# Kernel tuning notes

Hardware: AMD Instinct MI355X
Metric: run time of the kernel (lower is better)

Reference implementation:

```python
"""Four-layer hybrid post-norm decoder trunk (interleaved token mixers, macaron SwiGLU, DeepNorm).

Layer i uses token mixer (i mod 3): 0 = DSA sparse attention with a lightweight token indexer
and gathered top-k keys, 1 = FoX forgetting attention, 2 = DeepSeek-V3-style multi-head latent
attention. Every layer is: half-step SwiGLU FFN -> token mixer -> half-step SwiGLU FFN, each
sub-layer wrapped as x <- LayerNorm(ALPHA * x + sublayer(x)).

Inputs : x (BATCH, SEQ, D_MODEL) float32 plus the learned parameters built in setup_inputs().
Output : (BATCH, SEQ, D_MODEL) float32.
"""
import jax, jax.numpy as jnp
from jax import lax

D_MODEL = 1024
BATCH = 8
SEQ = 4096
DEPTH = 4

N_MIXERS = 3
HEAD_DIM = 64
N_HEADS = D_MODEL // HEAD_DIM
MIX_WIDTH = N_HEADS * HEAD_DIM
ROT_DIM = HEAD_DIM // 4
ROPE_THETA = 500000.0
Q_BLOCK = 128
IDX_HEADS = 8
IDX_DIM = 64
IDX_ROT = IDX_DIM // 4
TOPK_MAX = 256
DSA_BLOCK = 32
FOX_HEADS = N_HEADS
MLA_HEADS = N_HEADS
MLA_NOPE = 64
MLA_ROPE = 32
MLA_V = 64
Q_LORA = 384
KV_LORA = 256
D_FF = 2816
ALPHA = (2.0 * DEPTH) ** 0.25
BETA = (8.0 * DEPTH) ** -0.25
LN_EPS = 1e-5
RMS_EPS = 1e-6
N_DSA = (DEPTH + 2) // 3
N_FOX = (DEPTH + 1) // 3
N_MLA = DEPTH // 3
DSA_IN = 3 * MIX_WIDTH + IDX_HEADS * IDX_DIM + IDX_DIM + IDX_HEADS
FOX_IN = 3 * MIX_WIDTH + FOX_HEADS
MLA_IN = Q_LORA + KV_LORA + MLA_ROPE


def layer_norm(x, g, b):
    xf = x.astype(jnp.float32)
    mu = jnp.mean(xf, axis=-1, keepdims=True)
    var = jnp.mean(jnp.square(xf - mu), axis=-1, keepdims=True)
    return ((xf - mu) * lax.rsqrt(var + LN_EPS) * g.astype(jnp.float32) + b.astype(jnp.float32)).astype(x.dtype)


def rms_norm(x, g):
    xf = x.astype(jnp.float32)
    ms = jnp.mean(jnp.square(xf), axis=-1, keepdims=True)
    return (xf * lax.rsqrt(ms + RMS_EPS) * g.astype(jnp.float32)).astype(x.dtype)


def rope_tables(seq_len, dim):
    inv = ROPE_THETA ** (-jnp.arange(0, dim, 2, dtype=jnp.float32) / dim)
    ang = jnp.arange(seq_len, dtype=jnp.float32)[:, None] * inv[None, :]
    return jnp.cos(ang), jnp.sin(ang)


def apply_rope(x, cos, sin):
    half = x.shape[-1] // 2
    x1, x2 = x[..., :half], x[..., half:]
    c = cos[None, :, None, :].astype(x.dtype)
    s = sin[None, :, None, :].astype(x.dtype)
    return jnp.concatenate([x1 * c - x2 * s, x1 * s + x2 * c], axis=-1)


def partial_rope(x, cos, sin, rot):
    return jnp.concatenate([apply_rope(x[..., :rot], cos, sin), x[..., rot:]], axis=-1)


def swiglu(x, w13, w2):
    gate, up = jnp.split(x @ w13, 2, axis=-1)
    return (jax.nn.silu(gate) * up) @ w2


def causal_block_attention(q, k, v, scale, cum=None):
    """Causal softmax attention swept over 128-query blocks against the visible key prefix.
    q, k: (B, S, H, dk); v: (B, S, H, dv); cum: optional (B, H, S) cumulative log-forget."""
    S = q.shape[1]
    outs = []
    for i in range(S // Q_BLOCK):
        lo, hi = i * Q_BLOCK, (i + 1) * Q_BLOCK
        s = jnp.einsum('bqhd,bkhd->bhqk', q[:, lo:hi], k[:, :hi]).astype(jnp.float32) * scale
        if cum is not None:
            s = s + cum[:, :, lo:hi, None] - cum[:, :, None, :hi]
        mask = jnp.arange(lo, hi)[:, None] >= jnp.arange(hi)[None, :]
        p = jax.nn.softmax(jnp.where(mask, s, -jnp.inf), axis=-1).astype(v.dtype)
        outs.append(jnp.einsum('bhqk,bkhd->bqhd', p, v[:, :hi]))
    return jnp.concatenate(outs, axis=1)


def dsa_mixer(x, w_in, w_out, cos_p, sin_p):
    """DSA: indexer I[t,s] = sum_h w[t,h] relu(q_idx[t,h].k_idx[s]); keep top-k causal keys,
    gather them and run multi-head softmax attention (partial rotary) over the gathered set."""
    B, S, _ = x.shape
    d = MIX_WIDTH
    di = IDX_HEADS * IDX_DIM
    q, k, v, qi, ki, wi = jnp.split(x @ w_in, [d, 2 * d, 3 * d, 3 * d + di, 3 * d + di + IDX_DIM], axis=-1)
    q = partial_rope(q.reshape(B, S, N_HEADS, HEAD_DIM), cos_p, sin_p, ROT_DIM)
    k = partial_rope(k.reshape(B, S, N_HEADS, HEAD_DIM), cos_p, sin_p, ROT_DIM)
    v = v.reshape(B, S, N_HEADS, HEAD_DIM)
    qi = partial_rope(qi.reshape(B, S, IDX_HEADS, IDX_DIM), cos_p, sin_p, IDX_ROT)
    ki = partial_rope(ki.reshape(B, S, 1, IDX_DIM), cos_p, sin_p, IDX_ROT)[:, :, 0]
    wi = wi.astype(jnp.float32) * (IDX_HEADS ** -0.5)
    topk = min(TOPK_MAX, S // 4)
    scale = HEAD_DIM ** -0.5
    key_pos = jnp.arange(S)

    def block(i):
        lo = i * DSA_BLOCK
        t = lo + jnp.arange(DSA_BLOCK)
        qb = lax.dynamic_slice_in_dim(q, lo, DSA_BLOCK, axis=1)
        qib = lax.dynamic_slice_in_dim(qi, lo, DSA_BLOCK, axis=1)
        wib = lax.dynamic_slice_in_dim(wi, lo, DSA_BLOCK, axis=1)
        dots = jnp.einsum('bqhd,bkd->bqhk', qib, ki).astype(jnp.float32) * (IDX_DIM ** -0.5)
        idx_score = jnp.einsum('bqh,bqhk->bqk', wib, jax.nn.relu(dots))
        idx_score = jnp.where(t[:, None] >= key_pos[None, :], idx_score, -jnp.inf)
        _, sel = lax.top_k(idx_score, topk)
        ks = jax.vmap(lambda kk, ii: kk[ii])(k, sel)
        vs = jax.vmap(lambda vv, ii: vv[ii])(v, sel)
        logits = jnp.einsum('bqhd,bqkhd->bhqk', qb, ks).astype(jnp.float32) * scale
        valid = sel <= t[None, :, None]
        p = jax.nn.softmax(jnp.where(valid[:, None], logits, -jnp.inf), axis=-1).astype(v.dtype)
        return jnp.einsum('bhqk,bqkhd->bqhd', p, vs)

    out = lax.map(block, jnp.arange(S // DSA_BLOCK))
    out = jnp.transpose(out, (1, 0, 2, 3, 4)).reshape(B, S, d)
    return out @ w_out


def fox_mixer(x, w_in, b_f, w_out):
    """FoX forgetting attention: per-head forget gates f_j = sigmoid(w_f.x_j + b_f), logits carry
    the cumulative log-forget bias; no rotary in these heads."""
    B, S, _ = x.shape
    d = MIX_WIDTH
    q, k, v, f = jnp.split(x @ w_in, [d, 2 * d, 3 * d], axis=-1)
    q = q.reshape(B, S, FOX_HEADS, HEAD_DIM)
    k = k.reshape(B, S, FOX_HEADS, HEAD_DIM)
    v = v.reshape(B, S, FOX_HEADS, HEAD_DIM)
    log_f = jax.nn.log_sigmoid(f.astype(jnp.float32) + b_f.astype(jnp.float32))
    cum = jnp.transpose(jnp.cumsum(log_f, axis=1), (0, 2, 1))
    o = causal_block_attention(q, k, v, HEAD_DIM ** -0.5, cum)
    return o.reshape(B, S, d) @ w_out


def mla_mixer(x, w_dqkv, q_norm_g, w_uq, kv_norm_g, w_ukv, w_out, cos_m, sin_m):
    """Multi-head latent attention: low-rank q and kv latents (RMS-normed), per-head up-projection,
    decoupled rotary query parts and a single shared rotary key."""
    B, S, _ = x.shape
    cq, ckv, k_rope = jnp.split(x @ w_dqkv, [Q_LORA, Q_LORA + KV_LORA], axis=-1)
    q = (rms_norm(cq, q_norm_g) @ w_uq).reshape(B, S, MLA_HEADS, MLA_NOPE + MLA_ROPE)
    q_nope, q_rope = q[..., :MLA_NOPE], apply_rope(q[..., MLA_NOPE:], cos_m, sin_m)
    kv = (rms_norm(ckv, kv_norm_g) @ w_ukv).reshape(B, S, MLA_HEADS, MLA_NOPE + MLA_V)
    k_nope, v = kv[..., :MLA_NOPE], kv[..., MLA_NOPE:]
    k_rope = apply_rope(k_rope[:, :, None, :], cos_m, sin_m)
    q = jnp.concatenate([q_nope, q_rope], axis=-1)
    k = jnp.concatenate([k_nope, jnp.broadcast_to(k_rope, (B, S, MLA_HEADS, MLA_ROPE))], axis=-1)
    o = causal_block_attention(q, k, v, (MLA_NOPE + MLA_ROPE) ** -0.5)
    return o.reshape(B, S, MLA_HEADS * MLA_V) @ w_out


def setup_inputs(seed: int = 0) -> dict:
    key = jax.random.key(seed)
    ks = jax.random.split(key, 20)
    nrm = lambda k, shape, fan_in, s=1.0: jax.random.normal(k, shape, jnp.float32) * (fan_in ** -0.5) * s
    x = jax.random.normal(ks[0], (BATCH, SEQ, D_MODEL), jnp.float32)
    ffn1_w13 = nrm(ks[1], (DEPTH, D_MODEL, 2 * D_FF), D_MODEL)
    ffn1_w2 = nrm(ks[2], (DEPTH, D_FF, D_MODEL), D_FF, BETA)
    ffn2_w13 = nrm(ks[3], (DEPTH, D_MODEL, 2 * D_FF), D_MODEL)
    ffn2_w2 = nrm(ks[4], (DEPTH, D_FF, D_MODEL), D_FF, BETA)
    ln_g = 1.0 + 0.02 * jax.random.normal(ks[5], (DEPTH, 3, D_MODEL), jnp.float32)
    ln_b = 0.02 * jax.random.normal(ks[6], (DEPTH, 3, D_MODEL), jnp.float32)
    w_out = nrm(ks[7], (DEPTH, MIX_WIDTH, D_MODEL), MIX_WIDTH, BETA)
    dsa_w_in = nrm(ks[8], (N_DSA, D_MODEL, DSA_IN), D_MODEL)
    fox_w_in = nrm(ks[9], (N_FOX, D_MODEL, FOX_IN), D_MODEL)
    fox_b_f = (jnp.broadcast_to(jnp.linspace(1.0, 6.0, FOX_HEADS, dtype=jnp.float32), (N_FOX, FOX_HEADS))
               + 0.1 * jax.random.normal(ks[10], (N_FOX, FOX_HEADS), jnp.float32))
    mla_w_dqkv = nrm(ks[11], (N_MLA, D_MODEL, MLA_IN), D_MODEL)
    mla_q_norm_g = 1.0 + 0.02 * jax.random.normal(ks[12], (N_MLA, Q_LORA), jnp.float32)
    mla_w_uq = nrm(ks[13], (N_MLA, Q_LORA, MLA_HEADS * (MLA_NOPE + MLA_ROPE)), Q_LORA)
    mla_kv_norm_g = 1.0 + 0.02 * jax.random.normal(ks[14], (N_MLA, KV_LORA), jnp.float32)
    mla_w_ukv = nrm(ks[15], (N_MLA, KV_LORA, MLA_HEADS * (MLA_NOPE + MLA_V)), KV_LORA)
    return {"x": x, "ffn1_w13": ffn1_w13, "ffn1_w2": ffn1_w2, "ffn2_w13": ffn2_w13, "ffn2_w2": ffn2_w2,
            "ln_g": ln_g, "ln_b": ln_b, "w_out": w_out, "dsa_w_in": dsa_w_in, "fox_w_in": fox_w_in,
            "fox_b_f": fox_b_f, "mla_w_dqkv": mla_w_dqkv, "mla_q_norm_g": mla_q_norm_g,
            "mla_w_uq": mla_w_uq, "mla_kv_norm_g": mla_kv_norm_g, "mla_w_ukv": mla_w_ukv}


def reference(x, ffn1_w13, ffn1_w2, ffn2_w13, ffn2_w2, ln_g, ln_b, w_out, dsa_w_in, fox_w_in,
              fox_b_f, mla_w_dqkv, mla_q_norm_g, mla_w_uq, mla_kv_norm_g, mla_w_ukv):
    S = x.shape[1]
    cos_p, sin_p = rope_tables(S, ROT_DIM)
    cos_m, sin_m = rope_tables(S, MLA_ROPE)
    for i in range(DEPTH):
        x = layer_norm(ALPHA * x + 0.5 * swiglu(x, ffn1_w13[i], ffn1_w2[i]), ln_g[i, 0], ln_b[i, 0])
        kind, j = i % N_MIXERS, i // N_MIXERS
        if kind == 0:
            y = dsa_mixer(x, dsa_w_in[j], w_out[i], cos_p, sin_p)
        elif kind == 1:
            y = fox_mixer(x, fox_w_in[j], fox_b_f[j], w_out[i])
        else:
            y = mla_mixer(x, mla_w_dqkv[j], mla_q_norm_g[j], mla_w_uq[j], mla_kv_norm_g[j],
                          mla_w_ukv[j], w_out[i], cos_m, sin_m)
        x = layer_norm(ALPHA * x + y, ln_g[i, 1], ln_b[i, 1])
        x = layer_norm(ALPHA * x + 0.5 * swiglu(x, ffn2_w13[i], ffn2_w2[i]), ln_g[i, 2], ln_b[i, 2])
    return x
```

## Files before the change

### kernel.hip

```cpp
#include <hip/hip_runtime.h>
#include <hip/hip_cooperative_groups.h>
#include <cstdio>
#include <cstdint>
namespace cg = cooperative_groups;
#ifndef MK_MULTI
#define MK_MULTI 0
#endif
typedef __bf16 bf2_t __attribute__((ext_vector_type(2)));
typedef float f32x2_t __attribute__((ext_vector_type(2)));
__device__ __forceinline__ unsigned pk_bf16(float lo, float hi) { f32x2_t v = {lo, hi}; return __builtin_bit_cast(unsigned, __builtin_convertvector(v, bf2_t)); }
__device__ __forceinline__ float bf_lo(unsigned w) { return __uint_as_float(w << 16); }
__device__ __forceinline__ float bf_hi(unsigned w) { return __uint_as_float(w & 0xffff0000u); }
#define LOG2E 1.4426950408889634f
namespace pg8 {
#define PG8_LAS __attribute__((address_space(3)))
typedef unsigned short bf16_t;
typedef short bf16x8 __attribute__((ext_vector_type(8)));
typedef float f32x4 __attribute__((ext_vector_type(4)));
typedef unsigned u32x4 __attribute__((ext_vector_type(4)));
constexpr int BM = 256, BK = 64, HALF = 128, HTB = HALF * BK * 2  , STAGE_BYTES = 8 * HTB, NXCD = 8, WGM = 8;

__host__ __device__ __forceinline__ int lds_byte(int r, int c) { const int st = (r >> 4) * 2 + (c >> 5), rr = r & 15, cc = c & 31, ob = rr * 64 + cc * 2; return st * 1024 + (ob ^ (((ob >> 9) & 1) << 5)); }
__host__ __device__ __forceinline__ void stage_rc(int b, int& R, int& C) { const int st = b / 1024, sb = b % 1024, swz = sb ^ (((sb >> 9) & 1) << 5); R = (st >> 1) * 16 + swz / 64; C = (st & 1) * 32 + (swz % 64) / 2; }
__host__ __device__ __forceinline__ int perm32(int rho) { const int n = rho >> 4, i = rho & 15; return 8 * (i >> 2) + 4 * n + (i & 3); }
// ... 251 lines not shown
typedef float f32x16 __attribute__((ext_vector_type(16)));
typedef unsigned u32x2 __attribute__((ext_vector_type(2)));
constexpr int M_TOK = 32768, DM = 1024, SEQ = 4096, FFD = 2816;
constexpr size_t KiB = 1024, MiB = 1024 * 1024;
constexpr size_t WS_CSP = 1 * MiB, WS_CSM = 1 * MiB + 256 * KiB;
constexpr size_t WS_W = 2 * MiB, W_LSTRIDE = 35 * MiB;
constexpr size_t W13_OFF0 = 0, W2_OFF0 = 11 * MiB, W13_OFF1 = 16 * MiB + 512 * KiB, W2_OFF1 = 27 * MiB + 512 * KiB, WOUT_OFF = 33 * MiB;
constexpr size_t WS_WDSA = 142 * MiB, WDSA_STRIDE = 7 * MiB + 512 * KiB, WS_WFOX = 157 * MiB, WS_WDQKV = 163 * MiB + 512 * KiB, WS_WUQ = 165 * MiB, WS_WUKV = 166 * MiB + 128 * KiB;
constexpr size_t WS_XB = 168 * MiB, WS_BIG = 232 * MiB, WS_EXT = 424 * MiB;
constexpr int LDS_BYTES = 147456;
constexpr float ALPHA_DN = 1.681792830507429f;

__device__ __forceinline__ float wave_sum(float v) {
#pragma unroll
    for (int o = 1; o < 64; o <<= 1) v += __shfl_xor(v, o);
    return v;
}
#define LDS_WAIT() asm volatile("s_waitcnt lgkmcnt(0)" ::: "memory")

struct Params { const float* in[16]; float* out; unsigned char* ws; int ph_lo, ph_hi; };

__device__ __forceinline__ int srccol(int mode, int n, int Nsrc) {
    if (mode == 0) return n < Nsrc ? n : -1;
    if (mode == 1) { const int t = n >> 8, r = n & 255; return r < 128 ? t * 128 + r : 2816 + t * 128 + (r - 128); }
    if (mode == 2) {
        if (n >= 3656) return -1;
        if (n < 2048 || (n >= 3072 && n < 3648)) { const int j = n & 63; if (j < 16) return (n - j) + ((j & 1) ? 8 + (j >> 1) : (j >> 1)); }
        return n;
    }
    if (mode == 4) {
        if (n < 1024) return (n >> 6) * 96 + (n & 63);
        const int r = n - 1024, h = r >> 5, jj = r & 31; return h * 96 + 64 + ((jj & 1) ? 16 + (jj >> 1) : (jj >> 1));
    }
    if (n < 1024) return (n >> 6) * 128 + (n & 63);
    { const int r = n - 1024; return (r >> 6) * 128 + 64 + (r & 63); }
}
__device__ __forceinline__ void transpose_item(const float* W, int K, int Nsrc, bf16_t* WT, int mode, const float* gain, LAS float* scr, int item, int nblk, int lane) {
    const int kb = item / nblk, nb = item % nblk, k0 = 64 * kb, n0 = 32 * nb;
    const int sc = srccol(mode, n0 + (lane & 31), Nsrc);
#pragma unroll 8
    for (int i = 0; i < 32; ++i) { const int kk = 2 * i + (lane >> 5); float v = 0.f;
        if (sc >= 0) { v = W[(size_t)(k0 + kk) * Nsrc + sc]; if (gain) v *= gain[k0 + kk]; }
        scr[kk * 33 + (lane & 31)] = v; }
    LDS_WAIT(); asm volatile("" ::: "memory");
    const int c = lane & 7;
#pragma unroll
    for (int j = 0; j < 4; ++j) { const int n = (lane >> 3) + 8 * j; const LAS float* s = scr + (8 * c) * 33 + n;
        u32x4 o; o.x = pk_bf16(s[0 * 33], s[1 * 33]); o.y = pk_bf16(s[2 * 33], s[3 * 33]); o.z = pk_bf16(s[4 * 33], s[5 * 33]); o.w = pk_bf16(s[6 * 33], s[7 * 33]);
        *(u32x4*)(WT + (size_t)(n0 + n) * K + k0 + 8 * c) = o; }
    LDS_WAIT(); asm volatile("" ::: "memory");
}
__device__ __forceinline__ void prologue_phase(LAS unsigned char* lds, const Params& p, int G, int bid) {
    const int tid = opaque_tid(), lane = tid & 63, wid = __builtin_amdgcn_readfirstlane(tid >> 6);
    LAS float* scr = (LAS float*)(lds + wid * 8448);
    const int gw = bid * 8 + wid, NGW = G * 8;
    unsigned char* ws = p.ws;
    for (int j = 0; j < 26; ++j) {
        const float* W; const float* gain = nullptr; bf16_t* WT; int K = 1024, Nsrc, Npad, mode = 0;
        if (j < 16) { const int L = j >> 2, w = j & 3; unsigned char* lb = ws + WS_W + (size_t)L * W_LSTRIDE;
            if (w == 0) { W = p.in[1] + (size_t)L * 1024 * 5632; Nsrc = 5632; Npad = 5632; mode = 1; WT = (bf16_t*)(lb + W13_OFF0); }
            else if (w == 1) { W = p.in[2] + (size_t)L * 2816 * 1024; K = 2816; Nsrc = 1024; Npad = 1024; WT = (bf16_t*)(lb + W2_OFF0); }
            else if (w == 2) { W = p.in[3] + (size_t)L * 1024 * 5632; Nsrc = 5632; Npad = 5632; mode = 1; WT = (bf16_t*)(lb + W13_OFF1); }
            else { W = p.in[4] + (size_t)L * 2816 * 1024; K = 2816; Nsrc = 1024; Npad = 1024; WT = (bf16_t*)(lb + W2_OFF1); } }
        else if (j < 20) { const int L = j - 16; W = p.in[7] + (size_t)L * 1024 * 1024; Nsrc = 1024; Npad = 1024; WT = (bf16_t*)(ws + WS_W + (size_t)L * W_LSTRIDE + WOUT_OFF); }
        else if (j < 22) { W = p.in[8] + (size_t)(j - 20) * 1024 * 3656; Nsrc = 3656; Npad = 3840; mode = 2; WT = (bf16_t*)(ws + WS_WDSA + (size_t)(j - 20) * WDSA_STRIDE); }
        else if (j == 22) { W = p.in[9]; Nsrc = 3088; Npad = 3328; WT = (bf16_t*)(ws + WS_WFOX); }
        else if (j == 23) { W = p.in[11]; Nsrc = 672; Npad = 768; WT = (bf16_t*)(ws + WS_WDQKV); }
        else if (j == 24) { W = p.in[13]; K = 384; Nsrc = 1536; Npad = 1536; mode = 4; gain = p.in[12]; WT = (bf16_t*)(ws + WS_WUQ); }
        else { W = p.in[15]; K = 256; Nsrc = 2048; Npad = 2048; mode = 5; gain = p.in[14]; WT = (bf16_t*)(ws + WS_WUKV); }
        const int nblk = Npad / 32, nitems = (K / 64) * nblk;
        for (int it = gw; it < nitems; it += NGW) transpose_item(W, K, Nsrc, WT, mode, gain, scr, it, nblk, lane);
    }
    { const f32x4* x4 = (const f32x4*)p.in[0]; f32x4* o4 = (f32x4*)p.out; u32x2* xb = (u32x2*)(ws + WS_XB);
      const int nth = G * 512;
      for (int i = bid * 512 + tid; i < M_TOK * DM / 4; i += nth) { const f32x4 v = x4[i]; o4[i] = v; u32x2 w; w.x = pk_bf16(v[0], v[1]); w.y = pk_bf16(v[2], v[3]); xb[i] = w; } }
    { float* csp = (float*)(ws + WS_CSP); float* csm = (float*)(ws + WS_CSM); const int nth = G * 512;
      for (int i = bid * 512 + tid; i < 32768 + 65536; i += nth) {
          int t, d; float inv; float* dst;
          if (i < 32768) { t = i >> 3; d = i & 7; inv = powf(500000.0f, -(float)d * 0.125f); dst = csp + (size_t)i * 2; }
          else { const int i2 = i - 32768; t = i2 >> 4; d = i2 & 15; inv = powf(500000.0f, -(float)d * 0.0625f); dst = csm + (size_t)i2 * 2; }
          const float ang = (float)t * inv; dst[0] = cosf(ang); dst[1] = sinf(ang); } }
}

__device__ __forceinline__ void ln_phase(float* X, bf16_t* XB, const float* g, const float* b, int G, int bid) {
    const int tid = opaque_tid(), lane = tid & 63, wid = __builtin_amdgcn_readfirstlane(tid >> 6);
    const int gw = bid * 8 + wid, NGW = G * 8;
    f32x4 gv[4], bv[4];
#pragma unroll
    for (int j = 0; j < 4; ++j) { gv[j] = ((const f32x4*)g)[lane + 64 * j]; bv[j] = ((const f32x4*)b)[lane + 64 * j]; }
    for (int row = gw; row < M_TOK; row += NGW) {
        f32x4* xr = (f32x4*)(X + (size_t)row * DM) + lane;
        f32x4 v[4]; float s = 0.f;
#pragma unroll
        for (int j = 0; j < 4; ++j) { v[j] = xr[64 * j]; s += (v[j][0] + v[j][1]) + (v[j][2] + v[j][3]); }
        const float mean = wave_sum(s) * (1.f / DM); float s2 = 0.f;
#pragma unroll
        for (int j = 0; j < 4; ++j) { v[j] = v[j] - mean; s2 += (v[j][0] * v[j][0] + v[j][1] * v[j][1]) + (v[j][2] * v[j][2] + v[j][3] * v[j][3]); }
        const float rstd = 1.f / sqrtf(wave_sum(s2) * (1.f / DM) + 1e-5f);
        u32x2* o8 = (u32x2*)(XB + (size_t)row * DM) + lane;
#pragma unroll
        for (int j = 0; j < 4; ++j) { const f32x4 y = v[j] * rstd * gv[j] + bv[j]; xr[64 * j] = y; u32x2 w; w.x = pk_bf16(y[0], y[1]); w.y = pk_bf16(y[2], y[3]); o8[64 * j] = w; }
    }
}

__device__ __forceinline__ void fox_scan_phase(LAS unsigned char* lds, const float* LF, float* CUM, int G, int bid) {
    const int tid = opaque_tid(), lane = tid & 63, wid = tid >> 6;
    LAS float* wt = (LAS float*)lds;
    for (int seq = bid; seq < 128; seq += G) {
        const int b = seq >> 4, h = seq & 15;
        float v[8]; float run = 0.f;
#pragma unroll
        for (int e = 0; e < 8; ++e) { run += LF[((size_t)b * SEQ + tid * 8 + e) * 16 + h]; v[e] = run; }
        float x = run;
#pragma unroll
        for (int o = 1; o < 64; o <<= 1) { const float y = __shfl_up(x, o); if (lane >= o) x += y; }
        if (lane == 63) wt[wid] = x;
        __syncthreads();
        float off = x - run;
        for (int w = 0; w < wid; ++w) off += wt[w];
        float* dst = CUM + (size_t)seq * SEQ + tid * 8;
        f32x4 o0 = {v[0] + off, v[1] + off, v[2] + off, v[3] + off}, o1 = {v[4] + off, v[5] + off, v[6] + off, v[7] + off};
        *(f32x4*)dst = o0; *(f32x4*)(dst + 4) = o1;
        __syncthreads();
    }
}

__device__ __forceinline__ void mla_norm_phase(const bf16_t* C, bf16_t* CQN, bf16_t* CKVN, bf16_t* KR, const float* csm, int G, int bid) {
    const int tid = opaque_tid(), lane = tid & 63, wid = __builtin_amdgcn_readfirstlane(tid >> 6);
    const int gw = bid * 8 + wid, NGW = G * 8;
    for (int row = gw; row < M_TOK; row += NGW) {
        const bf16_t* c = C + (size_t)row * 768;
        float q[8]; float s1 = 0.f;
        if (lane < 48) { const u32x4 r = *(const u32x4*)(c + lane * 8);
            q[0] = bf_lo(r.x); q[1] = bf_hi(r.x); q[2] = bf_lo(r.y); q[3] = bf_hi(r.y); q[4] = bf_lo(r.z); q[5] = bf_hi(r.z); q[6] = bf_lo(r.w); q[7] = bf_hi(r.w);
#pragma unroll
            for (int e = 0; e < 8; ++e) s1 += q[e] * q[e]; }
        else {
#pragma unroll
            for (int e = 0; e < 8; ++e) q[e] = 0.f; }
        const float rq = 1.0f / sqrtf(wave_sum(s1) * (1.f / 384.f) + 1e-6f);
        const u32x2 r2 = *(const u32x2*)(c + 384 + lane * 4);
        float k0 = bf_lo(r2.x), k1 = bf_hi(r2.x), k2 = bf_lo(r2.y), k3 = bf_hi(r2.y);
        const float rk = 1.0f / sqrtf(wave_sum(k0 * k0 + k1 * k1 + k2 * k2 + k3 * k3) * (1.f / 256.f) + 1e-6f);
        if (lane < 48) { u32x4 w; w.x = pk_bf16(q[0] * rq, q[1] * rq); w.y = pk_bf16(q[2] * rq, q[3] * rq); w.z = pk_bf16(q[4] * rq, q[5] * rq); w.w = pk_bf16(q[6] * rq, q[7] * rq);
            *(u32x4*)(CQN + (size_t)row * 384 + lane * 8) = w; }
        { u32x2 w; w.x = pk_bf16(k0 * rk, k1 * rk); w.y = pk_bf16(k2 * rk, k3 * rk); *(u32x2*)(CKVN + (size_t)row * 256 + lane * 4) = w; }
        if (lane < 16) { const int t = row & 4095; const float x1 = __uint_as_float((unsigned)c[640 + lane] << 16), x2 = __uint_as_float((unsigned)c[656 + lane] << 16);
            const float cs = csm[((size_t)t * 16 + lane) * 2], sn = csm[((size_t)t * 16 + lane) * 2 + 1];
            *(unsigned*)(KR + (size_t)row * 32 + 2 * lane) = pk_bf16(x1 * cs - x2 * sn, x1 * sn + x2 * cs); }
    }
}

#define MFMA32(a, b, c) __builtin_amdgcn_mfma_f32_32x32x16_bf16((a), (b), (c), 0, 0, 0)
__device__ __forceinline__ void dsa_index_phase(LAS unsigned char* lds, const bf16_t* QI, const bf16_t* KI, const float* WI, unsigned long long* MASK, int G, int bid) {
    LAS unsigned* sc = (LAS unsigned*)lds;
    const int tid = opaque_tid(), lane = tid & 63, wid = __builtin_amdgcn_readfirstlane(tid >> 6), lq = lane & 31, hi = lane >> 5;
    for (int u = bid; u < 4096; u += G) {
        const int b = u >> 9, t0 = (u & 511) * 8; const size_t rowbase = (size_t)b * SEQ;
        if (t0 < 256) {
            const int t = t0 + wid, nb = t + 1 - 64 * lane;
            const unsigned long long word = nb >= 64 ? ~0ull : (nb <= 0 ? 0ull : ((1ull << nb) - 1ull));
            MASK[(rowbase + t) * 64 + lane] = word;
            continue;
        }
        const int nch = (t0 + 8 + 63) >> 6, ntile = 2 * nch;
        bf16x8 qa[2][4];
#pragma unroll
        for (int mt = 0; mt < 2; ++mt)
#pragma unroll
            for (int s = 0; s < 4; ++s) qa[mt][s] = *(const bf16x8*)(QI + (rowbase + t0 + 4 * mt + (lq >> 3)) * 512 + (lq & 7) * 64 + 16 * s + 8 * hi);
        f32x4 w4[8];
#pragma unroll
        for (int tl = 0; tl < 8; ++tl) w4[tl] = *(const f32x4*)(WI + (rowbase + t0 + tl) * 8 + 4 * hi);
        for (int tile = wid; tile < ntile; tile += 8) {
            const int key0 = tile * 32;
            bf16x8 kb[4];
#pragma unroll
            for (int s = 0; s < 4; ++s) kb[s] = *(const bf16x8*)(KI + (rowbase + key0 + lq) * 64 + 16 * s + 8 * hi);
            f32x16 c0, c1;
#pragma unroll
            for (int i = 0; i < 16; ++i) { c0[i] = 0.f; c1[i] = 0.f; }
#pragma unroll
            for (int s = 0; s < 4; ++s) { c0 = MFMA32(qa[0][s], kb[s], c0); c1 = MFMA32(qa[1][s], kb[s], c1); }
            float part[8];
#pragma unroll
            for (int g = 0; g < 4; ++g) {
                part[g] = (w4[g][0] * fmaxf(c0[4 * g], 0.f) + w4[g][1] * fmaxf(c0[4 * g + 1], 0.f)) + (w4[g][2] * fmaxf(c0[4 * g + 2], 0.f) + w4[g][3] * fmaxf(c0[4 * g + 3], 0.f));
                part[4 + g] = (w4[4 + g][0] * fmaxf(c1[4 * g], 0.f) + w4[4 + g][1] * fmaxf(c1[4 * g + 1], 0.f)) + (w4[4 + g][2] * fmaxf(c1[4 * g + 2], 0.f) + w4[4 + g][3] * fmaxf(c1[4 * g + 3], 0.f));
            }
#pragma unroll
            for (int tl = 0; tl < 8; ++tl) part[tl] += __shfl_xor(part[tl], 32);
            const int key = key0 + lq;
#pragma unroll
            for (int k = 0; k < 4; ++k) {
                const int tl = 4 * hi + k; const unsigned hm_ = (unsigned)(-hi); float f = __uint_as_float((__float_as_uint(part[k]) & ~hm_) | (__float_as_uint(part[4 + k]) & hm_));
                f = (f == 0.f) ? 0.f : f;
                const unsigned bits = __float_as_uint(f); unsigned uu = (bits & 0x80000000u) ? ~bits : (bits | 0x80000000u);
                if (key > t0 + tl) uu = 0u;
                sc[tl * 4096 + key] = uu;
            }
        }
        __syncthreads();
        {
            const LAS unsigned* row = sc + wid * 4096; const int t = t0 + wid;
            unsigned T = 0u;
            for (int bit = 31; bit >= 0; --bit) {
                const unsigned cand = T | (1u << bit); int cnt = 0;
#pragma unroll 4
                for (int c = 0; c < nch; ++c) cnt += __popcll(__ballot(row[64 * c + lane] >= cand));
                if (cnt >= 256) T = cand;
            }
            int ngt = 0;
#pragma unroll 4
            for (int c = 0; c < nch; ++c) ngt += __popcll(__ballot(row[64 * c + lane] > T));
            int r = 256 - ngt;
            for (int c = 0; c < 64; ++c) {
                unsigned long long word = 0ull;
                if (c < nch) {
                    const unsigned v = row[64 * c + lane];
                    const unsigned long long gt = __ballot(v > T); unsigned long long eq = __ballot(v == T);
                    const int pe = __popcll(eq); const int take = pe < r ? pe : (r > 0 ? r : 0);
                    for (int drop = pe - take; drop > 0; --drop) eq &= ~(1ull << (63 - __clzll(eq)));
                    r -= take; word = gt | eq;
                }
                if (lane == 0) MASK[(rowbase + t) * 64 + c] = word;
            }
        }
        __syncthreads();
    }
}

struct AttnArgs { const bf16_t* Q; const bf16_t* K; const bf16_t* V; bf16_t* O; const bf16_t* QR; const bf16_t* KR; const float* CUM; const unsigned long long* MASK; };
template <int MODE>
__device__ __forceinline__ void attn_phase(LAS unsigned char* lds, const AttnArgs a, int G, int bid) {
    constexpr int DQK = (MODE == 2) ? 96 : 64, NKS = DQK / 16, KROW = (DQK + 8) * 2, VROW = 144;
    constexpr int KBUF = 64 * KROW, VBUF = 64 * VROW, OFF_K = 0, OFF_V = 2 * KBUF, OFF_C = OFF_V + 2 * VBUF;
    const int tid = opaque_tid(), lane = tid & 63, wid = __builtin_amdgcn_readfirstlane(tid >> 6), lq = lane & 31, hi = lane >> 5;
    const int qq = (lane & 15) >> 2, pp = lane & 3, blk = (lane >> 4) & 1;
    const float NEG = -__builtin_inff();
    for (int ui = bid; ui < 2048; ui += G) {
        const int w = ui & 255, j = ui >> 8, xcd = w & 7, ii = w >> 3, bh = xcd + 8 * (ii >> 1), half = ii & 1, jj = j >> 1;
        const int qb = half == 0 ? ((j & 1) ? 12 - 4 * jj : 15 - 4 * jj) : ((j & 1) ? 13 - 4 * jj : 14 - 4 * jj);
        const int b = bh >> 4, h = bh & 15; const size_t rowbase = (size_t)b * SEQ;
        const int q0 = qb * 256 + wid * 32, qg = q0 + lq, nkt = 4 * qb + 4, ktd = q0 >> 6;
        bf16x8 qf[NKS];
#pragma unroll
        for (int s = 0; s < 4; ++s) qf[s] = *(const bf16x8*)(a.Q + (rowbase + qg) * 1024 + h * 64 + 16 * s + 8 * hi);
        if constexpr (MODE == 2) {
#pragma unroll
            for (int s = 4; s < 6; ++s) qf[s] = *(const bf16x8*)(a.QR + (rowbase + qg) * 512 + h * 32 + 16 * (s - 4) + 8 * hi);
        }
        f32x16 o0, o1;
#pragma unroll
        for (int i = 0; i < 16; ++i) { o0[i] = 0.f; o1[i] = 0.f; }
        float m_run = -1e30f, l_run = 0.f;
        u32x4 rk, rv, rk2 = {0u, 0u, 0u, 0u}; float rc = 0.f;
        unsigned long long mw_cur = 0ull, mw_next = 0ull;
        const int lrow = tid >> 3, lcc = tid & 7;
#define ATT_LOADG(kt_) do { const size_t gr_ = rowbase + 64 * (kt_) + lrow; \
            rk = *(const u32x4*)(a.K + gr_ * 1024 + h * 64 + lcc * 8); rv = *(const u32x4*)(a.V + gr_ * 1024 + h * 64 + lcc * 8); \
            if constexpr (MODE == 2) { if (tid < 256) rk2 = *(const u32x4*)(a.KR + (rowbase + 64 * (kt_) + (tid >> 2)) * 32 + (tid & 3) * 8); } \
            if constexpr (MODE == 1) { if (tid < 64) rc = a.CUM[(size_t)bh * SEQ + 64 * (kt_) + tid]; } } while (0)
#define ATT_STORE(buf_) do { *(LAS u32x4*)(lds + OFF_K + (buf_) * KBUF + lrow * KROW + lcc * 16) = rk; *(LAS u32x4*)(lds + OFF_V + (buf_) * VBUF + lrow * VROW + lcc * 16) = rv; \
            if constexpr (MODE == 2) { if (tid < 256) *(LAS u32x4*)(lds + OFF_K + (buf_) * KBUF + (tid >> 2) * KROW + 128 + (tid & 3) * 16) = rk2; } \
            if constexpr (MODE == 1) { if (tid < 64) *(LAS float*)(lds + OFF_C + (buf_) * 256 + tid * 4) = rc; } } while (0)
        ATT_LOADG(0); ATT_STORE(0);
        if constexpr (MODE == 0) mw_cur = a.MASK[(rowbase + qg) * 64];
        __syncthreads();
        for (int kt = 0; kt < nkt; ++kt) {
            const int buf = kt & 1;
            if (kt + 1 < nkt) ATT_LOADG(kt + 1);
            if constexpr (MODE == 0) { if (kt + 1 <= ktd) mw_next = a.MASK[(rowbase + qg) * 64 + kt + 1]; }
            if (kt <= ktd) {
                const LAS unsigned char* kbp = lds + OFF_K + buf * KBUF; const LAS unsigned char* vbp = lds + OFF_V + buf * VBUF;
                f32x16 s0, s1;
#pragma unroll
                for (int i = 0; i < 16; ++i) { s0[i] = 0.f; s1[i] = 0.f; }
#pragma unroll
                for (int s = 0; s < NKS; ++s) {
                    const bf16x8 a0 = *(const LAS bf16x8*)(kbp + lq * KROW + (16 * s + 8 * hi) * 2);
                    const bf16x8 a1 = *(const LAS bf16x8*)(kbp + (32 + lq) * KROW + (16 * s + 8 * hi) * 2);
                    s0 = MFMA32(a0, qf[s], s0); s1 = MFMA32(a1, qf[s], s1);
                }
                if constexpr (MODE == 1) {
                    const LAS unsigned char* cb = lds + OFF_C + buf * 256;
#pragma unroll
                    for (int g = 0; g < 4; ++g) { const f32x4 ca = *(const LAS f32x4*)(cb + (8 * g + 4 * hi) * 4), cc = *(const LAS f32x4*)(cb + (32 + 8 * g + 4 * hi) * 4);
#pragma unroll
                        for (int e = 0; e < 4; ++e) { s0[4 * g + e] -= ca[e]; s1[4 * g + e] -= cc[e]; } }
                }
                if constexpr (MODE == 0) {
                    const unsigned wl = (unsigned)mw_cur >> (4 * hi), wh = (unsigned)(mw_cur >> 32) >> (4 * hi);
#pragma unroll
                    for (int i = 0; i < 16; ++i) { const int pos = (i & 3) + 8 * (i >> 2); if (!((wl >> pos) & 1u)) s0[i] = NEG; if (!((wh >> pos) & 1u)) s1[i] = NEG; }
                } else {
                    if (kt == ktd) {
                        const int kbase = 64 * kt + 4 * hi;
#pragma unroll
                        for (int i = 0; i < 16; ++i) { const int kl = (i & 3) + 8 * (i >> 2); if (kbase + kl > qg) s0[i] = NEG; if (kbase + 32 + kl > qg) s1[i] = NEG; }
                    }
                }
                float mx = fmaxf(s0[0], s1[0]);
#pragma unroll
                for (int i = 1; i < 16; ++i) mx = fmaxf(mx, fmaxf(s0[i], s1[i]));
                mx = fmaxf(mx, __shfl_xor(mx, 32));
                const float mn = fmaxf(m_run, mx), alpha = __builtin_amdgcn_exp2f(m_run - mn);
                m_run = mn;
                float ls = 0.f;
#pragma unroll
                for (int i = 0; i < 16; ++i) { s0[i] = __builtin_amdgcn_exp2f(s0[i] - mn); s1[i] = __builtin_amdgcn_exp2f(s1[i] - mn); ls += s0[i] + s1[i]; }
                l_run = l_run * alpha + ls;
#pragma unroll
                for (int i = 0; i < 16; ++i) { o0[i] *= alpha; o1[i] *= alpha; }
                bf16x8 pf[4];
#pragma unroll
                for (int s = 0; s < 2; ++s) {
                    u32x4 t0, t1;
                    t0.x = pk_bf16(s0[8 * s], s0[8 * s + 1]); t0.y = pk_bf16(s0[8 * s + 2], s0[8 * s + 3]); t0.z = pk_bf16(s0[8 * s + 4], s0[8 * s + 5]); t0.w = pk_bf16(s0[8 * s + 6], s0[8 * s + 7]);
                    t1.x = pk_bf16(s1[8 * s], s1[8 * s + 1]); t1.y = pk_bf16(s1[8 * s + 2], s1[8 * s + 3]); t1.z = pk_bf16(s1[8 * s + 4], s1[8 * s + 5]); t1.w = pk_bf16(s1[8 * s + 6], s1[8 * s + 7]);
                    pf[s] = __builtin_bit_cast(bf16x8, t0); pf[2 + s] = __builtin_bit_cast(bf16x8, t1);
                }
#pragma unroll
                for (int ks = 0; ks < 4; ++ks) {
#pragma unroll
                    for (int dh = 0; dh < 2; ++dh) {
                        const LAS unsigned char* ap = vbp + (16 * ks + 4 * hi + qq) * VROW + (32 * dh + 16 * blk + 4 * pp) * 2;
                        const s16x4 lo4 = __builtin_amdgcn_ds_read_tr16_b64_v4i16((LAS s16x4*)ap);
                        const s16x4 hi4 = __builtin_amdgcn_ds_read_tr16_b64_v4i16((LAS s16x4*)(ap + 8 * VROW));
                        const bf16x8 av = __builtin_shufflevector(lo4, hi4, 0, 1, 2, 3, 4, 5, 6, 7);
                        if (dh == 0) o0 = MFMA32(av, pf[ks], o0); else o1 = MFMA32(av, pf[ks], o1);
                    }
                }
            }
            if (kt + 1 < nkt) ATT_STORE(buf ^ 1);
            __syncthreads();
            mw_cur = mw_next;
        }
        const float lt = l_run + __shfl_xor(l_run, 32), inv = 1.0f / lt;
        bf16_t* op = a.O + (rowbase + qg) * 1024 + h * 64 + 4 * hi;
#pragma unroll
        for (int g = 0; g < 4; ++g) {
            u32x2 w0, w1;
            w0.x = pk_bf16(o0[4 * g] * inv, o0[4 * g + 1] * inv); w0.y = pk_bf16(o0[4 * g + 2] * inv, o0[4 * g + 3] * inv);
            w1.x = pk_bf16(o1[4 * g] * inv, o1[4 * g + 1] * inv); w1.y = pk_bf16(o1[4 * g + 2] * inv, o1[4 * g + 3] * inv);
            *(u32x2*)(op + 8 * g) = w0; *(u32x2*)(op + 32 + 8 * g) = w1;
        }
#undef ATT_LOADG
#undef ATT_STORE
    }
}
__global__ void __launch_bounds__(512, 2) mega(Params p) {
    extern __shared__ __attribute__((aligned(16))) unsigned char lds_raw[];
    LAS unsigned char* lds = (LAS unsigned char*)lds_raw;
    cg::grid_group grid = cg::this_grid();
    const int G = gridDim.x, bid = blockIdx.x;
    unsigned char* ws = p.ws;
    int ph = 0; const int lo = p.ph_lo, hi = p.ph_hi;
#define RUN() (ph >= lo && ph < hi)
#define SEAM() do { if (ph >= lo && ph + 1 < hi) grid.sync(); ++ph; } while (0)
    bf16_t* XB = (bf16_t*)(ws + WS_XB);
    bf16_t* HB = (bf16_t*)(ws + WS_BIG);
    bf16_t* QO = (bf16_t*)(ws + WS_BIG); bf16_t* KB = (bf16_t*)(ws + WS_BIG + 64 * MiB); bf16_t* VB = (bf16_t*)(ws + WS_BIG + 128 * MiB);
    const float* csp = (const float*)(ws + WS_CSP); const float* csm = (const float*)(ws + WS_CSM);
    bf16_t* QI = (bf16_t*)(ws + WS_EXT); bf16_t* KI = (bf16_t*)(ws + WS_EXT + 32 * MiB); float* WI = (float*)(ws + WS_EXT + 36 * MiB); unsigned long long* MASK = (unsigned long long*)(ws + WS_EXT + 37 * MiB);
    float* LF = (float*)(ws + WS_EXT); float* CUM = (float*)(ws + WS_EXT + 2 * MiB);
    bf16_t* CQN = (bf16_t*)(ws + WS_EXT); bf16_t* CKVN = (bf16_t*)(ws + WS_EXT + 24 * MiB); bf16_t* KR = (bf16_t*)(ws + WS_EXT + 40 * MiB); bf16_t* QR = (bf16_t*)(ws + WS_EXT + 42 * MiB);
    bf16_t* CB = (bf16_t*)(ws + WS_BIG);

    if (RUN()) prologue_phase(lds, p, G, bid);
    SEAM();
    for (int L = 0; L < 4; ++L) {
        const int kind = L % 3, jm = L / 3;
        unsigned char* lw = ws + WS_W + (size_t)L * W_LSTRIDE;
        for (int sub = 0; sub < 3; ++sub) {
            if (sub != 1) {
                if (RUN()) {
                    pg8::Gemm g{XB, (const bf16_t*)(lw + (sub == 0 ? W13_OFF0 : W13_OFF1)), M_TOK, 5632, 1024};
                    pg8::StaticOrder S; S.init(M_TOK, 5632, G, bid);
                    pg8::EpiSwiglu E{HB};
                    pg8::gemm_phase<pg8::EpiSwiglu, pg8::StaticOrder, true, true>(lds, g, S, E);
                }
                SEAM();
            } else {
                if (RUN()) {
                    pg8::EpiProj E{}; E.QO = QO; E.KB = KB; E.VB = VB; E.csp = csp; E.csm = csm; E.wscale = 0.35355339059327373f * 0.125f;
                    const bf16_t* Bt; int N;
                    if (kind == 0) { E.mode = 1; E.X0 = QI; E.KI = KI; E.F0 = WI; E.qscale = 0.125f * LOG2E; Bt = (const bf16_t*)(ws + WS_WDSA + (size_t)jm * WDSA_STRIDE); N = 3840; }
                    else if (kind == 1) { E.mode = 2; E.F0 = LF; E.bfox = p.in[10]; E.qscale = 0.125f * LOG2E; Bt = (const bf16_t*)(ws + WS_WFOX); N = 3328; }
                    else { E.mode = 3; E.X0 = CB; E.qscale = 1.f; Bt = (const bf16_t*)(ws + WS_WDQKV); N = 768; }
                    pg8::Gemm g{XB, Bt, M_TOK, N, 1024};
                    pg8::StaticOrder S; S.init(M_TOK, N, G, bid);
                    pg8::gemm_phase<pg8::EpiProj, pg8::StaticOrder, true, true>(lds, g, S, E);
                }
                SEAM();
                if (kind == 0) {
                    if (RUN()) dsa_index_phase(lds, QI, KI, WI, MASK, G, bid);
                    SEAM();
                    if (RUN()) { AttnArgs a{QO, KB, VB, QO, nullptr, nullptr, nullptr, MASK}; attn_phase<0>(lds, a, G, bid); }
                    SEAM();
                } else if (kind == 1) {
                    if (RUN()) fox_scan_phase(lds, LF, CUM, G, bid);
                    SEAM();
                    if (RUN()) { AttnArgs a{QO, KB, VB, QO, nullptr, nullptr, CUM, nullptr}; attn_phase<1>(lds, a, G, bid); }
                    SEAM();
                } else {
                    if (RUN()) mla_norm_phase(CB, CQN, CKVN, KR, csm, G, bid);
                    SEAM();
                    if (RUN()) {
                        for (int gi = 0; gi < 2; ++gi) {
                            pg8::EpiProj E{}; E.QO = QO; E.KB = KB; E.VB = VB; E.csp = csp; E.csm = csm; E.X0 = QR; E.mode = 4 + gi; E.qscale = 0.10206207261596575f * LOG2E;
                            const int N = gi == 0 ? 1536 : 2048, K = gi == 0 ? 384 : 256;
                            pg8::Gemm g{gi == 0 ? CQN : CKVN, (const bf16_t*)(ws + (gi == 0 ? WS_WUQ : WS_WUKV)), M_TOK, N, K};
                            pg8::StaticOrder S; S.init(M_TOK, N, G, bid);
                            pg8::gemm_phase<pg8::EpiProj, pg8::StaticOrder, true, true>(lds, g, S, E);
                        }
                    }
                    SEAM();
                    if (RUN()) { AttnArgs a{QO, KB, VB, QO, QR, KR, nullptr, nullptr}; attn_phase<2>(lds, a, G, bid); }
                    SEAM();
                }
            }
            if (RUN()) {
                const bf16_t* A = sub != 1 ? HB : QO; const int K = sub != 1 ? FFD : 1024;
                const bf16_t* Bt = (const bf16_t*)(lw + (sub == 0 ? W2_OFF0 : (sub == 2 ? W2_OFF1 : WOUT_OFF)));
                pg8::Gemm g{A, Bt, M_TOK, 1024, K};
                pg8::StaticOrder S; S.init(M_TOK, 1024, G, bid);
                pg8::EpiResid E{p.out, ALPHA_DN, sub != 1 ? 0.5f : 1.0f};
                pg8::gemm_phase<pg8::EpiResid, pg8::StaticOrder, true, true>(lds, g, S, E);
            }
            SEAM();
            if (RUN()) ln_phase(p.out, XB, p.in[5] + (size_t)(L * 3 + sub) * 1024, p.in[6] + (size_t)(L * 3 + sub) * 1024, G, bid);
            SEAM();
        }
    }
}
constexpr int N_PHASES = 46;

extern "C" void kernel_launch(void* const* d_in, const int* in_sizes, int n_in, void* d_out, int out_size, void* d_ws, size_t ws_size, hipStream_t stream) {
    static int grid = 0;
    if (grid == 0) {
        int dev = 0, cus = 0, per_cu = 0;
        hipGetDevice(&dev);
        hipDeviceGetAttribute(&cus, hipDeviceAttributeMultiprocessorCount, dev);
        if (hipFuncSetAttribute((const void*)mega, hipFuncAttributeMaxDynamicSharedMemorySize, LDS_BYTES) != hipSuccess) fprintf(stderr, "kernel_launch: hipFuncSetAttribute failed\n");
        if (hipOccupancyMaxActiveBlocksPerMultiprocessor(&per_cu, (const void*)mega, 512, LDS_BYTES) != hipSuccess || per_cu < 1) { fprintf(stderr, "kernel_launch: occupancy query says %d\n", per_cu); per_cu = 1; }
        (void)hipGetLastError();
        grid = cus * 1;
        if (ws_size < 498 * MiB) fprintf(stderr, "kernel_launch: workspace too small: %zu\n", ws_size);
        if (n_in != 16) fprintf(stderr, "kernel_launch: expected 16 inputs, got %d\n", n_in);
    }
    Params p{};
    for (int i = 0; i < 16; ++i) p.in[i] = (const float*)d_in[i];
    p.out = (float*)d_out; p.ws = (unsigned char*)d_ws;
#if MK_MULTI
    for (int ph = 0; ph < N_PHASES; ++ph) { p.ph_lo = ph; p.ph_hi = ph + 1; hipLaunchKernelGGL(mega, dim3(grid), dim3(512), LDS_BYTES, stream, p); }
#else
    p.ph_lo = 0; p.ph_hi = 1 << 20;
    void* args[] = {&p};
    hipError_t e = hipLaunchCooperativeKernel((const void*)mega, dim3(grid), dim3(512), args, LDS_BYTES, stream);
    if (e != hipSuccess) fprintf(stderr, "cooperative launch failed: %s (grid %d)\n", hipGetErrorString(e), grid);
#endif
}
```

Baseline: 12.95 ms.

## Register-cache DSA top-k selection, prefetch indexer keys, write attention output to XB

Rewrites the DSA top-k threshold search so each lane keeps its scores in registers, specialised for 32 or 64 chunks. The search exits early when the count hits exactly 256, and each lane now writes its own mask word, where before lane 0 wrote all 64 serially. Indexer key tiles are software-prefetched one iteration ahead. Attention output goes to XB instead of in place to QO, and REP_* repeat macros (default 1) are added for profiling. These changes raise register pressure in exchange for fewer LDS reads and serial stores.

```diff
diff --git a/kernel.hip b/kernel.hip
--- a/kernel.hip
+++ b/kernel.hip
@@ -427,6 +427,35 @@
 }
 
 #define MFMA32(a, b, c) __builtin_amdgcn_mfma_f32_32x32x16_bf16((a), (b), (c), 0, 0, 0)
+template <int NV>
+__device__ __forceinline__ void dsa_select(const LAS unsigned* row, int nch, int lane, unsigned long long* mrow) {
+    unsigned v[NV];
+#pragma unroll
+    for (int c = 0; c < NV; ++c) v[c] = (c < nch) ? row[64 * c + lane] : 0u;
+    unsigned T = 0u; bool exact = false;
+    for (int bit = 31; bit >= 0; --bit) {
+        const unsigned cand = T | (1u << bit); int cnt = 0;
+#pragma unroll
+        for (int c = 0; c < NV; ++c) { cnt += __popcll(__ballot(v[c] >= cand)); asm volatile("" : "+s"(cnt)); }
+        if (cnt >= 256) { T = cand; if (cnt == 256) { exact = true; break; } }
+    }
+    int r = 1 << 30;
+    if (!exact) { int ngt = 0;
+#pragma unroll
+        for (int c = 0; c < NV; ++c) { ngt += __popcll(__ballot(v[c] > T)); asm volatile("" : "+s"(ngt)); }
+        r = 256 - ngt; }
+    unsigned long long myword = 0ull;
+#pragma unroll
+    for (int c = 0; c < NV; ++c) {
+        const unsigned long long gt = __ballot(v[c] > T); unsigned long long eq = __ballot(v[c] == T);
+        const int pe = __popcll(eq); const int take = pe < r ? pe : (r > 0 ? r : 0);
+        for (int drop = pe - take; drop > 0; --drop) eq &= ~(1ull << (63 - __clzll(eq)));
+        r -= take; const unsigned long long word = gt | eq;
+        if (lane == c) myword = word;
+        asm volatile("" : "+s"(r), "+v"(myword));
+    }
+    mrow[lane] = myword;
+}
 __device__ __forceinline__ void dsa_index_phase(LAS unsigned char* lds, const bf16_t* QI, const bf16_t* KI, const float* WI, unsigned long long* MASK, int G, int bid) {
     LAS unsigned* sc = (LAS unsigned*)lds;
     const int tid = opaque_tid(), lane = tid & 63, wid = __builtin_amdgcn_readfirstlane(tid >> 6), lq = lane & 31, hi = lane >> 5;
@@ -447,11 +476,19 @@
         f32x4 w4[8];
 #pragma unroll
         for (int tl = 0; tl < 8; ++tl) w4[tl] = *(const f32x4*)(WI + (rowbase + t0 + tl) * 8 + 4 * hi);
+        bf16x8 kn[4];
+        const bf16_t* kbase = KI + (rowbase + lq) * 64 + 8 * hi;
+#pragma unroll
+        for (int s = 0; s < 4; ++s) kn[s] = *(const bf16x8*)(kbase + (size_t)wid * 32 * 64 + 16 * s);
         for (int tile = wid; tile < ntile; tile += 8) {
             const int key0 = tile * 32;
             bf16x8 kb[4];
 #pragma unroll
-            for (int s = 0; s < 4; ++s) kb[s] = *(const bf16x8*)(KI + (rowbase + key0 + lq) * 64 + 16 * s + 8 * hi);
+            for (int s = 0; s < 4; ++s) kb[s] = kn[s];
+            if (tile + 8 < ntile) {
+#pragma unroll
+                for (int s = 0; s < 4; ++s) kn[s] = *(const bf16x8*)(kbase + (size_t)(tile + 8) * 32 * 64 + 16 * s);
+            }
             f32x16 c0, c1;
 #pragma unroll
             for (int i = 0; i < 16; ++i) { c0[i] = 0.f; c1[i] = 0.f; }
@@ -477,29 +514,8 @@
         }
         __syncthreads();
         {
-            const LAS unsigned* row = sc + wid * 4096; const int t = t0 + wid;
-            unsigned T = 0u;
-            for (int bit = 31; bit >= 0; --bit) {
-                const unsigned cand = T | (1u << bit); int cnt = 0;
-#pragma unroll 4
-                for (int c = 0; c < nch; ++c) cnt += __popcll(__ballot(row[64 * c + lane] >= cand));
-                if (cnt >= 256) T = cand;
-            }
-            int ngt = 0;
-#pragma unroll 4
-            for (int c = 0; c < nch; ++c) ngt += __popcll(__ballot(row[64 * c + lane] > T));
-            int r = 256 - ngt;
-            for (int c = 0; c < 64; ++c) {
-                unsigned long long word = 0ull;
-                if (c < nch) {
-                    const unsigned v = row[64 * c + lane];
-                    const unsigned long long gt = __ballot(v > T); unsigned long long eq = __ballot(v == T);
-                    const int pe = __popcll(eq); const int take = pe < r ? pe : (r > 0 ? r : 0);
-                    for (int drop = pe - take; drop > 0; --drop) eq &= ~(1ull << (63 - __clzll(eq)));
-                    r -= take; word = gt | eq;
-                }
-                if (lane == 0) MASK[(rowbase + t) * 64 + c] = word;
-            }
+            const LAS unsigned* row = sc + wid * 4096; unsigned long long* mrow = MASK + (rowbase + t0 + wid) * 64;
+            if (nch <= 32) dsa_select<32>(row, nch, lane, mrow); else dsa_select<64>(row, nch, lane, mrow);
         }
         __syncthreads();
     }
@@ -624,6 +640,15 @@
 #undef ATT_STORE
     }
 }
+#ifndef REP_ATTN
+#define REP_ATTN 1
+#endif
+#ifndef REP_IDX
+#define REP_IDX 1
+#endif
+#ifndef REP_G13
+#define REP_G13 1
+#endif
 __global__ void __launch_bounds__(512, 2) mega(Params p) {
     extern __shared__ __attribute__((aligned(16))) unsigned char lds_raw[];
     LAS unsigned char* lds = (LAS unsigned char*)lds_raw;
@@ -653,7 +678,7 @@
                     pg8::Gemm g{XB, (const bf16_t*)(lw + (sub == 0 ? W13_OFF0 : W13_OFF1)), M_TOK, 5632, 1024};
                     pg8::StaticOrder S; S.init(M_TOK, 5632, G, bid);
                     pg8::EpiSwiglu E{HB};
-                    pg8::gemm_phase<pg8::EpiSwiglu, pg8::StaticOrder, true, true>(lds, g, S, E);
+                    for (int rep = 0; rep < REP_G13; ++rep) pg8::gemm_phase<pg8::EpiSwiglu, pg8::StaticOrder, true, true>(lds, g, S, E);
                 }
                 SEAM();
             } else {
@@ -669,14 +694,14 @@
                 }
                 SEAM();
                 if (kind == 0) {
-                    if (RUN()) dsa_index_phase(lds, QI, KI, WI, MASK, G, bid);
+                    if (RUN()) for (int rep = 0; rep < REP_IDX; ++rep) dsa_index_phase(lds, QI, KI, WI, MASK, G, bid);
                     SEAM();
-                    if (RUN()) { AttnArgs a{QO, KB, VB, QO, nullptr, nullptr, nullptr, MASK}; attn_phase<0>(lds, a, G, bid); }
+                    if (RUN()) { AttnArgs a{QO, KB, VB, XB, nullptr, nullptr, nullptr, MASK}; for (int rep = 0; rep < REP_ATTN; ++rep) attn_phase<0>(lds, a, G, bid); }
                     SEAM();
                 } else if (kind == 1) {
                     if (RUN()) fox_scan_phase(lds, LF, CUM, G, bid);
                     SEAM();
-                    if (RUN()) { AttnArgs a{QO, KB, VB, QO, nullptr, nullptr, CUM, nullptr}; attn_phase<1>(lds, a, G, bid); }
+                    if (RUN()) { AttnArgs a{QO, KB, VB, XB, nullptr, nullptr, CUM, nullptr}; for (int rep = 0; rep < REP_ATTN; ++rep) attn_phase<1>(lds, a, G, bid); }
                     SEAM();
                 } else {
                     if (RUN()) mla_norm_phase(CB, CQN, CKVN, KR, csm, G, bid);
@@ -691,12 +716,12 @@
                         }
                     }
                     SEAM();
-                    if (RUN()) { AttnArgs a{QO, KB, VB, QO, QR, KR, nullptr, nullptr}; attn_phase<2>(lds, a, G, bid); }
+                    if (RUN()) { AttnArgs a{QO, KB, VB, XB, QR, KR, nullptr, nullptr}; for (int rep = 0; rep < REP_ATTN; ++rep) attn_phase<2>(lds, a, G, bid); }
                     SEAM();
                 }
             }
             if (RUN()) {
-                const bf16_t* A = sub != 1 ? HB : QO; const int K = sub != 1 ? FFD : 1024;
+                const bf16_t* A = sub != 1 ? HB : XB; const int K = sub != 1 ? FFD : 1024;
                 const bf16_t* Bt = (const bf16_t*)(lw + (sub == 0 ? W2_OFF0 : (sub == 2 ? W2_OFF1 : WOUT_OFF)));
                 pg8::Gemm g{A, Bt, M_TOK, 1024, K};
                 pg8::StaticOrder S; S.init(M_TOK, 1024, G, bid);
```

After: 11.02 ms. -14.9%, faster.
